# Performance work log

Measured on AMD Instinct MI355X. Metric: run time of the kernel, lower is better.

Reference implementation:

```python
"""Four-layer hybrid bidirectional encoder trunk.

Layer pattern (DEPTH=4): [A+B] -> [C] -> [A+B] -> [C], each token-mixer sub-layer
followed by a ConvFFN channel mixer.
  A: windowed grouped-query attention (|t-s|<=128) with per-head sink logit, banded blocks.
  B: LongNet-style dilated sliding-window attention, head groups (w,d) in
     {(128,1),(512,4),(2048,16)}, keys gathered by stride, group outputs merged by
     softmax-denominator weights.
  C: differential attention (two softmax maps, learned lambda, per-head RMSNorm).
All softmax heads use ALiBi (-m_h*|t-s|). Every sub-layer: sandwich RMSNorm with
adaLN shift/scale (pre) and gate (post) from the conditioning vector c.

Inputs: x (BATCH, SEQ, D_MODEL), c (BATCH, D_MODEL) + stacked per-layer parameters.
Output: (BATCH, SEQ, D_MODEL).
"""
import math
import jax
import jax.numpy as jnp
from jax import lax

D_MODEL = 2048
BATCH = 2
SEQ = 4096
DEPTH = 4

HEAD_DIM = 128
N_MIX_HEADS = D_MODEL // HEAD_DIM
A_Q_HEADS = N_MIX_HEADS // 4
A_KV_HEADS = max(1, A_Q_HEADS // 2)
A_GROUP = A_Q_HEADS // A_KV_HEADS
A_RADIUS = 128
B_PAIRS = ((128, 1), (512, 4), (2048, 16))
B_N_GROUPS = len(B_PAIRS)
B_HEADS_PER_GROUP = (N_MIX_HEADS - A_Q_HEADS) // B_N_GROUPS
B_KV_HEADS = B_HEADS_PER_GROUP
AB_IN_WIDTH = HEAD_DIM * (A_Q_HEADS + 2 * A_KV_HEADS + B_N_GROUPS * B_HEADS_PER_GROUP + 2 * B_KV_HEADS)
AB_OUT_WIDTH = HEAD_DIM * (A_Q_HEADS + B_HEADS_PER_GROUP)
C_HEADS = D_MODEL // (2 * HEAD_DIM)
C_IN_WIDTH = 3 * D_MODEL
D_FF = (D_MODEL * 43 // 16 + 127) // 128 * 128
CONV_WIDTH = 3
QBLOCK = 128
EPS = 1e-6
NEG_INF = -1e30
N_EVEN = (DEPTH + 1) // 2
N_ODD = DEPTH // 2


def rms_norm(x, g):
    xf = x.astype(jnp.float32)
    y = xf * lax.rsqrt(jnp.mean(xf * xf, axis=-1, keepdims=True) + EPS)
    return (y * g.astype(jnp.float32)).astype(x.dtype)


def alibi_slopes(n):
    return 2.0 ** (-8.0 * jnp.arange(1, n + 1, dtype=jnp.float32) / n)


def banded_attention(q, k, v, radius, slopes, step, sink=None):
    """Bidirectional band attention |i-j|<=radius in blocks of `radius` queries.
    q: (Z, L, Hk, G, Dh); k, v: (Z, L, Hk, Dh); slopes/sink: (Hk, G).
    ALiBi distance = step*|i-j|. Returns out (Z, L, Hk, G, Dh), log-denominator (Z, L, Hk, G)."""
    z, length, hk, g, dh = q.shape
    nb = -(-length // radius)
    pad = nb * radius - length
    qb = jnp.pad(q, ((0, 0), (0, pad), (0, 0), (0, 0), (0, 0))).reshape(z, nb, radius, hk, g, dh)
    kv_pad = ((0, 0), (radius, radius + pad), (0, 0), (0, 0))

    def windows(t):
        tb = jnp.pad(t, kv_pad).reshape(z, nb + 2, radius, hk, dh)
        return jnp.concatenate([tb[:, :-2], tb[:, 1:-1], tb[:, 2:]], axis=2)

    kw, vw = windows(k), windows(v)
    s = jnp.einsum('znqhgd,znkhd->znhgqk', qb, kw).astype(jnp.float32) * (dh ** -0.5)
    qpos = jnp.arange(nb * radius).reshape(nb, radius)
    kpos = jnp.arange(nb)[:, None] * radius - radius + jnp.arange(3 * radius)[None, :]
    dist = jnp.abs(kpos[:, None, :] - qpos[:, :, None])
    valid = (dist <= radius) & (kpos >= 0)[:, None, :] & (kpos < length)[:, None, :]
    bias = -(slopes.astype(jnp.float32)[None, :, :, None, None]
             * (step * dist).astype(jnp.float32)[:, None, None])
    s = jnp.where(valid[:, None, None], s + bias, NEG_INF)
    m = s.max(axis=-1)
    if sink is not None:
        sk = sink.astype(jnp.float32)[None, None, :, :, None]
        m = jnp.maximum(m, sk)
    p = jnp.exp(s - m[..., None])
    den = p.sum(axis=-1)
    if sink is not None:
        den = den + jnp.exp(sk - m)
    o = jnp.einsum('znhgqk,znkhd->znqhgd', p.astype(v.dtype), vw).astype(jnp.float32)
    den_t = jnp.transpose(den, (0, 1, 4, 2, 3))
    lse_t = jnp.transpose(m + jnp.log(den), (0, 1, 4, 2, 3))
    o = (o / den_t[..., None]).reshape(z, nb * radius, hk, g, dh)[:, :length]
    lse = lse_t.reshape(z, nb * radius, hk, g)[:, :length]
    return o.astype(q.dtype), lse


def fold_stride(t, d):
    b, s = t.shape[0], t.shape[1]
    rest = t.shape[2:]
    t = jnp.moveaxis(t.reshape((b, s // d, d) + rest), 2, 1)
    return t.reshape((b * d, s // d) + rest)


def unfold_stride(t, d, b):
    l = t.shape[1]
    rest = t.shape[2:]
    t = jnp.moveaxis(t.reshape((b, d, l) + rest), 1, 2)
    return t.reshape((b, l * d) + rest)


def local_dilated_mixer(h, w_in, w_out, sink):
    """Mixers A and B as parallel head groups of one combined projection."""
    b, s, _ = h.shape
    proj = h @ w_in
    sizes = [A_Q_HEADS * HEAD_DIM, A_KV_HEADS * HEAD_DIM, A_KV_HEADS * HEAD_DIM,
             B_N_GROUPS * B_HEADS_PER_GROUP * HEAD_DIM, B_KV_HEADS * HEAD_DIM, B_KV_HEADS * HEAD_DIM]
    idx = [sum(sizes[:i + 1]) for i in range(len(sizes) - 1)]
    qa, ka, va, qb, kb, vb = jnp.split(proj, idx, axis=-1)
    slopes = alibi_slopes(N_MIX_HEADS)

    qa = qa.reshape(b, s, A_KV_HEADS, A_GROUP, HEAD_DIM)
    ka = ka.reshape(b, s, A_KV_HEADS, HEAD_DIM)
    va = va.reshape(b, s, A_KV_HEADS, HEAD_DIM)
    oa, _ = banded_attention(qa, ka, va, A_RADIUS, slopes[:A_Q_HEADS].reshape(A_KV_HEADS, A_GROUP), 1,
                             sink=sink.reshape(A_KV_HEADS, A_GROUP))
    oa = oa.reshape(b, s, A_Q_HEADS * HEAD_DIM)

    qb = qb.reshape(b, s, B_N_GROUPS, B_HEADS_PER_GROUP, HEAD_DIM)
    kb = kb.reshape(b, s, B_KV_HEADS, HEAD_DIM)
    vb = vb.reshape(b, s, B_KV_HEADS, HEAD_DIM)
    outs, lses = [], []
    for gi, (window, dil) in enumerate(B_PAIRS):
        radius = window // (2 * dil)
        start = A_Q_HEADS + gi * B_HEADS_PER_GROUP
        sl = slopes[start:start + B_HEADS_PER_GROUP][:, None]
        o, lse = banded_attention(fold_stride(qb[:, :, gi], dil)[:, :, :, None, :],
                                  fold_stride(kb, dil), fold_stride(vb, dil), radius, sl, dil)
        outs.append(unfold_stride(o[:, :, :, 0], dil, b))
        lses.append(unfold_stride(lse[..., 0], dil, b))
    wts = jax.nn.softmax(jnp.stack(lses, axis=0), axis=0)
    ob = jnp.sum(wts[..., None] * jnp.stack(outs, axis=0).astype(jnp.float32), axis=0)
    ob = ob.astype(h.dtype).reshape(b, s, B_HEADS_PER_GROUP * HEAD_DIM)
    return jnp.concatenate([oa, ob], axis=-1) @ w_out


def diff_attention(h, w_in, w_out, lam_params, subln_g, lambda_init):
    """Mixer C: dense bidirectional differential attention, swept in query blocks."""
    b, s, _ = h.shape
    q, k, v = jnp.split(h @ w_in, 3, axis=-1)
    q = q.reshape(b, s, C_HEADS, 2, HEAD_DIM)
    k = k.reshape(b, s, C_HEADS, 2, HEAD_DIM)
    v = v.reshape(b, s, C_HEADS, 2 * HEAD_DIM)
    lp = lam_params.astype(jnp.float32)
    lam = jnp.exp(jnp.sum(lp[0] * lp[1])) - jnp.exp(jnp.sum(lp[2] * lp[3])) + lambda_init
    slopes = alibi_slopes(C_HEADS)
    nb = s // QBLOCK
    qblocks = jnp.moveaxis(q.reshape(b, nb, QBLOCK, C_HEADS, 2, HEAD_DIM), 1, 0)
    kpos = jnp.arange(s)
    scale = HEAD_DIM ** -0.5

    def block(args):
        qblk, start = args
        sc = jnp.einsum('bqhjd,bkhjd->bhjqk', qblk, k).astype(jnp.float32) * scale
        qpos = start + jnp.arange(QBLOCK)
        dist = jnp.abs(qpos[:, None] - kpos[None, :]).astype(jnp.float32)
        sc = sc - slopes[None, :, None, None, None] * dist
        a = jax.nn.softmax(sc, axis=-1)
        attn = a[:, :, 0] - lam * a[:, :, 1]
        return jnp.einsum('bhqk,bkhe->bqhe', attn.astype(v.dtype), v)

    o = lax.map(block, (qblocks, jnp.arange(nb) * QBLOCK))
    o = jnp.moveaxis(o, 0, 1).reshape(b, s, C_HEADS, 2 * HEAD_DIM)
    o = rms_norm(o, subln_g) * (1.0 - lambda_init)
    return o.reshape(b, s, D_MODEL) @ w_out


def conv_ffn(h, w_up, conv_w, conv_b, w_down):
    """Gated MLP with centred depthwise conv (width 3) on the activated branch."""
    gate, up = jnp.split(h @ w_up, 2, axis=-1)
    gp = jnp.pad(gate, ((0, 0), (1, 1), (0, 0)))
    gate = gp[:, :-2] * conv_w[0] + gp[:, 1:-1] * conv_w[1] + gp[:, 2:] * conv_w[2] + conv_b
    return (jax.nn.gelu(gate, approximate=True) * up) @ w_down


def setup_inputs(seed: int = 0) -> dict:
    key = jax.random.key(seed)
    ks = jax.random.split(key, 16)

    def nrm(k, shape, scale):
        return jax.random.normal(k, shape, jnp.float32) * scale

    return {
        "x": nrm(ks[0], (BATCH, SEQ, D_MODEL), 1.0),
        "c": nrm(ks[1], (BATCH, D_MODEL), 1.0),
        "ada_w": nrm(ks[2], (DEPTH, D_MODEL, 6 * D_MODEL), D_MODEL ** -0.5),
        "ada_b": nrm(ks[3], (DEPTH, 6 * D_MODEL), 0.02),
        "norm_g": 1.0 + nrm(ks[4], (DEPTH, 4, D_MODEL), 0.02),
        "ab_w_in": nrm(ks[5], (N_EVEN, D_MODEL, AB_IN_WIDTH), D_MODEL ** -0.5),
        "ab_w_out": nrm(ks[6], (N_EVEN, AB_OUT_WIDTH, D_MODEL), AB_OUT_WIDTH ** -0.5),
        "a_sink": nrm(ks[7], (N_EVEN, A_Q_HEADS), 0.5),
        "c_w_in": nrm(ks[8], (N_ODD, D_MODEL, C_IN_WIDTH), D_MODEL ** -0.5),
        "c_w_out": nrm(ks[9], (N_ODD, D_MODEL, D_MODEL), D_MODEL ** -0.5),
        "c_lambda": nrm(ks[10], (N_ODD, 4, HEAD_DIM), 0.1),
        "c_subln_g": 1.0 + nrm(ks[11], (N_ODD, 2 * HEAD_DIM), 0.02),
        "ffn_w_up": nrm(ks[12], (DEPTH, D_MODEL, 2 * D_FF), D_MODEL ** -0.5),
        "ffn_conv_w": nrm(ks[13], (DEPTH, CONV_WIDTH, D_FF), CONV_WIDTH ** -0.5),
        "ffn_conv_b": nrm(ks[14], (DEPTH, D_FF), 0.02),
        "ffn_w_down": nrm(ks[15], (DEPTH, D_FF, D_MODEL), D_FF ** -0.5),
    }


def reference(x, c, ada_w, ada_b, norm_g, ab_w_in, ab_w_out, a_sink, c_w_in, c_w_out,
              c_lambda, c_subln_g, ffn_w_up, ffn_conv_w, ffn_conv_b, ffn_w_down):
    cond = jax.nn.silu(c)
    for layer in range(DEPTH):
        mod = cond @ ada_w[layer] + ada_b[layer]
        sh1, sc1, g1, sh2, sc2, g2 = [m[:, None, :] for m in jnp.split(mod, 6, axis=-1)]
        h = rms_norm(x, norm_g[layer, 0]) * (1.0 + sc1) + sh1
        j = layer // 2
        if layer % 2 == 0:
            y = local_dilated_mixer(h, ab_w_in[j], ab_w_out[j], a_sink[j])
        else:
            lambda_init = 0.8 - 0.6 * math.exp(-0.3 * layer)
            y = diff_attention(h, c_w_in[j], c_w_out[j], c_lambda[j], c_subln_g[j], lambda_init)
        x = x + g1 * rms_norm(y, norm_g[layer, 1])
        h = rms_norm(x, norm_g[layer, 2]) * (1.0 + sc2) + sh2
        y = conv_ffn(h, ffn_w_up[layer], ffn_conv_w[layer], ffn_conv_b[layer], ffn_w_down[layer])
        x = x + g2 * rms_norm(y, norm_g[layer, 3])
    return x
```

## Files before the change

### kernel.hip

```cpp
#include <hip/hip_runtime.h>
#include <cstdio>
#include <cstdint>
namespace pg8 {
#define PG8_LAS __attribute__((address_space(3)))
typedef unsigned short bf16_t;
typedef short bf16x8 __attribute__((ext_vector_type(8)));
typedef float f32x4 __attribute__((ext_vector_type(4)));
typedef unsigned u32x4 __attribute__((ext_vector_type(4)));
constexpr int BM = 256, BK = 64, HALF = 128, HTB = HALF * BK * 2  , STAGE_BYTES = 8 * HTB, NXCD = 8, WGM = 8;

__host__ __device__ __forceinline__ int lds_byte(int r, int c) { const int st = (r >> 4) * 2 + (c >> 5), rr = r & 15, cc = c & 31, ob = rr * 64 + cc * 2; return st * 1024 + (ob ^ (((ob >> 9) & 1) << 5)); }
__host__ __device__ __forceinline__ void stage_rc(int b, int& R, int& C) { const int st = b / 1024, sb = b % 1024, swz = sb ^ (((sb >> 9) & 1) << 5); R = (st >> 1) * 16 + swz / 64; C = (st & 1) * 32 + (swz % 64) / 2; }
__host__ __device__ __forceinline__ int perm32(int rho) { const int n = rho >> 4, i = rho & 15; return 8 * (i >> 2) + 4 * n + (i & 3); }

struct Unit { int pm, pn; };
struct Gemm { const bf16_t* A; const bf16_t* Bt; int M, N, K; };

struct StaticOrder {
    int nM, nN, nwg, G, c;
    __host__ __device__ void init(int M, int N, int G_, int c_) { nM = M / BM; nN = N / BM; nwg = nM * nN; G = G_; c = c_; }
    __host__ __device__ bool next(int i, Unit& u) const {
        const long L = (long)i * G + c; if (L >= nwg) return false;
        int wgid = (int)L; { const int q = nwg / NXCD, r = nwg % NXCD, xcd = wgid % NXCD, off = wgid / NXCD; wgid = (xcd < r ? xcd * (q + 1) : r * (q + 1) + (xcd - r) * q) + off; }
        const int nig = WGM * nN, gid = wgid / nig, fm = gid * WGM, gsz = (nM - fm) < WGM ? (nM - fm) : WGM;
// ... 154 lines not shown
        if (!has_next) break;
#pragma unroll
        for (int a = 0; a < 2; ++a)
#pragma unroll
            for (int b = 0; b < 2; ++b)
#pragma unroll
                for (int m = 0; m < 4; ++m)
#pragma unroll
                    for (int n = 0; n < 2; ++n) acc[a][b][m][n] = (f32x4){0.f, 0.f, 0.f, 0.f};
        cur = nxt; cA = nA; cB = nB; ++ui;
        if constexpr (ALIGN_EPI) { if (wr == 1) PG8_BAR; }
    }
    PG8_WAIT_V(0);
    if constexpr (!ALIGN_EPI) { if (wr == 0) PG8_BAR; }
    PG8_BAR;
    if constexpr (Epi::AFTER_DRAIN) { E.fused(acc, cur, wr, wc, fr, fq, lds, wid, lane); S.done(cur); }
#undef PG8_SA
#undef PG8_SB
#undef PG8_STAGE
#undef PG8_LDA
#undef PG8_LDB
#undef PG8_MMA
#undef PG8_WAIT_V
#undef PG8_WAIT_L
#undef PG8_BAR
#undef PG8_SCHED
}
}
namespace att {
typedef unsigned short bf16;
using bf16x8 = __attribute__((ext_vector_type(8))) short;
using s16x4  = __attribute__((ext_vector_type(4))) short;
using f32x16 = __attribute__((ext_vector_type(16))) float;
using u32x4  = __attribute__((ext_vector_type(4))) unsigned;
constexpr int   D = 128, NW = 8, QBLK = 32, KVBLK = 64;
constexpr float SCALE = 0.088388347648318440f;
constexpr float THR = 8.f;
constexpr int SHM_V = KVBLK * D * 2, SHM_K = KVBLK * D * 2, SHM_ATTN = 2 * SHM_V + 2 * SHM_K + NW * 64 * 4;
constexpr float MASKED = -1e30f, M_INIT = -1e28f;
#define KSWZ(row, colB) ((row) * 256 + ((colB) ^ (((row) & 7) << 4)))
#define SBAR() __builtin_amdgcn_sched_barrier(0)
__device__ __forceinline__ int crow(int r, int hi) { return (r & 3) + 8 * (r >> 2) + 4 * hi; }
__device__ __forceinline__ unsigned cvtpk(float lo, float hi) {
  unsigned r; asm volatile("v_cvt_pk_bf16_f32 %0, %1, %2" : "=v"(r) : "v"(lo), "v"(hi)); return r;
}
__device__ __forceinline__ void partialSM(f32x16& p0, f32x16& p1, float& m_reg, float& mn, float& alpha) {
  constexpr float C = SCALE * 1.4426950408889634f;
  float pmax = p0[0];
#pragma unroll
  for (int r = 1; r < 16; ++r) pmax = fmaxf(pmax, p0[r]);
#pragma unroll
  for (int r = 0; r < 16; ++r) pmax = fmaxf(pmax, p1[r]);
  { auto rr = __builtin_amdgcn_permlane32_swap(__float_as_uint(pmax), __float_as_uint(pmax), false, false);
    pmax = fmaxf(__uint_as_float(rr[0]), __uint_as_float(rr[1])); }
  if (__builtin_expect(__all(pmax - m_reg <= THR / SCALE), 1)) { mn = m_reg; alpha = 1.f; }
  else { mn = fmaxf(m_reg, pmax); alpha = __builtin_amdgcn_exp2f((m_reg - mn) * C); m_reg = mn; }
  float mnC = -mn * C;
#pragma unroll
  for (int r = 0; r < 16; ++r) p0[r] = fmaf(p0[r], C, mnC);
#pragma unroll
  for (int r = 0; r < 16; ++r) p1[r] = fmaf(p1[r], C, mnC);
#pragma unroll
  for (int r = 0; r < 16; ++r) p0[r] = __builtin_amdgcn_exp2f(p0[r]);
}
__device__ __forceinline__ void finishSM(f32x16& p0, f32x16& p1, float alpha, float& l_reg, bf16x8& pa0, bf16x8& pa1, bf16x8& pa2, bf16x8& pa3) {
#pragma unroll
  for (int r = 0; r < 16; ++r) p1[r] = __builtin_amdgcn_exp2f(p1[r]);
  float ps = 0;
#pragma unroll
  for (int r = 0; r < 16; ++r) ps += p0[r];
#pragma unroll
  for (int r = 0; r < 16; ++r) ps += p1[r];
  { auto rr = __builtin_amdgcn_permlane32_swap(__float_as_uint(ps), __float_as_uint(ps), false, false);
    ps = __uint_as_float(rr[0]) + __uint_as_float(rr[1]); }
  l_reg = l_reg * alpha + ps;
#define PK4(P, BASE, OUT) do { unsigned a0 = cvtpk(P[BASE + 0], P[BASE + 1]), a1 = cvtpk(P[BASE + 2], P[BASE + 3]);   \
    unsigned b0 = cvtpk(P[BASE + 4], P[BASE + 5]), b1 = cvtpk(P[BASE + 6], P[BASE + 7]);                              \
    auto r0 = __builtin_amdgcn_permlane32_swap(a0, b0, false, false); auto r1 = __builtin_amdgcn_permlane32_swap(a1, b1, false, false); \
    u32x4 w = {r0[0], r1[0], r0[1], r1[1]}; OUT = *reinterpret_cast<bf16x8*>(&w); } while (0)
  PK4(p0, 0, pa0); PK4(p0, 8, pa1); PK4(p1, 0, pa2); PK4(p1, 8, pa3);
#undef PK4
}
template <bool BAND>
__device__ __forceinline__ void qkt(f32x16& p0, f32x16& p1, const bf16* Ks, const bf16x8* qr, int r32, int hi, float dq, float kf0, float nsl, float radius, float Lf) {
#pragma unroll
  for (int r = 0; r < 16; ++r) {
    const float c0 = (float)((r & 3) + 8 * (r >> 2));
    const float d0 = dq - c0, d1 = dq - (c0 + 32.f);
    float b0 = nsl * fabsf(d0), b1 = nsl * fabsf(d1);
    if (BAND) {
      const float ka = kf0 + c0, kb = kf0 + (c0 + 32.f);
      const bool v0 = (fabsf(d0) <= radius) && (ka >= 0.f) && (ka < Lf);
      const bool v1 = (fabsf(d1) <= radius) && (kb >= 0.f) && (kb < Lf);
      b0 = v0 ? b0 : MASKED; b1 = v1 ? b1 : MASKED;
    }
    p0[r] = b0; p1[r] = b1;
  }
#pragma unroll
  for (int d0 = 0; d0 < 8; ++d0) { int cb = (d0 * 16 + hi * 8) * 2;
    bf16x8 b0 = *reinterpret_cast<const bf16x8*>((const char*)Ks + KSWZ(r32, cb));
    bf16x8 b1 = *reinterpret_cast<const bf16x8*>((const char*)Ks + KSWZ(32 + r32, cb));
    p0 = __builtin_amdgcn_mfma_f32_32x32x16_bf16(b0, qr[d0], p0, 0, 0, 0);
    p1 = __builtin_amdgcn_mfma_f32_32x32x16_bf16(b1, qr[d0], p1, 0, 0, 0); }
}
__device__ __forceinline__ int v_st(int k, int c) { const int kk = (k & ~0xC) | ((k & 4) << 1) | ((k & 8) >> 1); return ((kk >> 3) * 4 + (c >> 5)) * 512 + ((kk & 7) * 32 + (c & 31)) * 2; }
__device__ __forceinline__ int v_rd_base(int lane) { return ((lane & 3) << 3) | (((lane >> 2) & 3) << 6) | (((lane >> 4) & 1) << 5) | (((lane >> 5) & 1) << 8); }
constexpr int v_rd_off(int d0, int ks, int half) { return d0 * 512 + ks * 4096 + half * 2048; }
template <int OFF> __device__ __forceinline__ s16x4 tr_read(int vb) {
  s16x4 r; asm volatile("ds_read_b64_tr_b16 %0, %1 offset:%2" : "=&v"(r) : "v"(vb), "i"(OFF) : "memory"); return r;
}
template <int D0> __device__ __forceinline__ void pv_one(f32x16& od, int vb, bf16x8 pa0, bf16x8 pa1, bf16x8 pa2, bf16x8 pa3) {
  const s16x4 l0 = tr_read<v_rd_off(D0, 0, 0)>(vb), h0 = tr_read<v_rd_off(D0, 0, 1)>(vb), l1 = tr_read<v_rd_off(D0, 1, 0)>(vb), h1 = tr_read<v_rd_off(D0, 1, 1)>(vb);
  const s16x4 l2 = tr_read<v_rd_off(D0, 2, 0)>(vb), h2 = tr_read<v_rd_off(D0, 2, 1)>(vb), l3 = tr_read<v_rd_off(D0, 3, 0)>(vb), h3 = tr_read<v_rd_off(D0, 3, 1)>(vb);
  asm volatile("s_waitcnt lgkmcnt(0)" ::: "memory"); SBAR();
#define PK(L, H) (bf16x8){L[0], L[1], L[2], L[3], H[0], H[1], H[2], H[3]}
  od = __builtin_amdgcn_mfma_f32_32x32x16_bf16(pa0, PK(l0, h0), od, 0, 0, 0);
  od = __builtin_amdgcn_mfma_f32_32x32x16_bf16(pa1, PK(l1, h1), od, 0, 0, 0);
  od = __builtin_amdgcn_mfma_f32_32x32x16_bf16(pa2, PK(l2, h2), od, 0, 0, 0);
  od = __builtin_amdgcn_mfma_f32_32x32x16_bf16(pa3, PK(l3, h3), od, 0, 0, 0);
#undef PK
}
__device__ __forceinline__ void pv_d0(f32x16* o, int vb, bf16x8 pa0, bf16x8 pa1, bf16x8 pa2, bf16x8 pa3) {
  pv_one<0>(o[0], vb, pa0, pa1, pa2, pa3); pv_one<1>(o[1], vb, pa0, pa1, pa2, pa3); pv_one<2>(o[2], vb, pa0, pa1, pa2, pa3); pv_one<3>(o[3], vb, pa0, pa1, pa2, pa3);
}

#define ATT_GAS __attribute__((address_space(1)))
struct UnitArgs {
  const ATT_GAS bf16* Q; long ldq;
  const ATT_GAS bf16* K; const ATT_GAS bf16* V; long ldk;
  int q0, L, kt0, nt;
  float nsl, radius, m_init, l_init;
  ATT_GAS float* Of; ATT_GAS bf16* Ob; long ldo;
  ATT_GAS float* lse; long ldl;
};

template <bool BAND, int SDEPTH>
__device__ __forceinline__ void attn_unit(const UnitArgs& a_in, char* lds) {
  UnitArgs a = a_in;
  asm volatile("" : "+s"(a.Q), "+s"(a.ldq), "+s"(a.K), "+s"(a.V), "+s"(a.ldk));
  asm volatile("" : "+s"(a.q0), "+s"(a.L), "+s"(a.kt0), "+s"(a.nt));
  asm volatile("" : "+s"(a.Of), "+s"(a.Ob), "+s"(a.ldo), "+s"(a.lse), "+s"(a.ldl));
  int tid_ = threadIdx.x; asm volatile("" : "+v"(tid_));
  const int tid = tid_, wid = tid >> 6, lane = tid & 63, r32 = lane & 31, hi = lane >> 5;
  bf16* V_lds = (bf16*)lds; bf16* K_lds = (bf16*)(lds + 2 * SHM_V);
  float* ws = (float*)(lds + 2 * SHM_V + 2 * SHM_K) + wid * 64; float* li_l = ws; float* al_l = ws + 32;
  float m_reg = a.m_init, l_reg = a.l_init; f32x16 o[4] = {}; bf16x8 qr[8];
  const ATT_GAS bf16* Qw = a.Q + (long)(wid * QBLK + r32) * a.ldq + hi * 8;
#pragma unroll
  for (int d0 = 0; d0 < 8; ++d0) qr[d0] = *reinterpret_cast<const ATT_GAS bf16x8*>(Qw + d0 * 16);
  const int sr = tid >> 4, sc = (tid & 15) * 8, vst0 = v_st(sr, sc), vst1 = v_st(32 + sr, sc);
  const int vb0 = (int)(uintptr_t)V_lds + v_rd_base(lane);
  const float qf = (float)(a.q0 + wid * QBLK + r32), Lf = (float)a.L, nsl = a.nsl, radius = a.radius;
  const int Lm1 = a.L - 1, kt0 = a.kt0;
  const ATT_GAS bf16* Kp = a.K; const ATT_GAS bf16* Vp = a.V; const long ldk = a.ldk;
  struct { bf16x8 vs0, vs1, ks0, ks1; } sr_[SDEPTH];
  const unsigned lofs = (unsigned)((sr * ldk + sc) * 2);
  const ATT_GAS char* Kc = (const ATT_GAS char*)Kp; const ATT_GAS char* Vc = (const ATT_GAS char*)Vp; const long ldk32 = 32 * ldk * 2, ldk64 = 64 * ldk * 2;
#define SLOAD(i, t) do { if constexpr (BAND) { const int k0_ = (kt0 + (t)) * KVBLK; int ra_ = k0_ + sr, rb_ = k0_ + 32 + sr;                   \
    ra_ = ra_ < 0 ? 0 : (ra_ > Lm1 ? Lm1 : ra_); rb_ = rb_ < 0 ? 0 : (rb_ > Lm1 ? Lm1 : rb_);                                          \
    sr_[i].vs0 = *reinterpret_cast<const ATT_GAS bf16x8*>(&Vp[(long)ra_ * ldk + sc]); sr_[i].vs1 = *reinterpret_cast<const ATT_GAS bf16x8*>(&Vp[(long)rb_ * ldk + sc]); \
    sr_[i].ks0 = *reinterpret_cast<const ATT_GAS bf16x8*>(&Kp[(long)ra_ * ldk + sc]); sr_[i].ks1 = *reinterpret_cast<const ATT_GAS bf16x8*>(&Kp[(long)rb_ * ldk + sc]); } \
  else { const long tb_ = (long)(kt0 + (t)) * ldk64;                                                                                       \
    sr_[i].vs0 = *reinterpret_cast<const ATT_GAS bf16x8*>(Vc + tb_ + lofs); sr_[i].vs1 = *reinterpret_cast<const ATT_GAS bf16x8*>(Vc + tb_ + ldk32 + lofs); \
    sr_[i].ks0 = *reinterpret_cast<const ATT_GAS bf16x8*>(Kc + tb_ + lofs); sr_[i].ks1 = *reinterpret_cast<const ATT_GAS bf16x8*>(Kc + tb_ + ldk32 + lofs); } } while (0)
#define SWRITE(b, i) do { *(bf16x8*)((char*)V_lds + (b) * SHM_V + vst0) = sr_[i].vs0;          \
    *(bf16x8*)((char*)V_lds + (b) * SHM_V + vst1) = sr_[i].vs1; int kc = sc * 2;               \
    *(bf16x8*)((char*)K_lds + (b) * SHM_K + KSWZ(sr, kc)) = sr_[i].ks0;                       \
    *(bf16x8*)((char*)K_lds + (b) * SHM_K + KSWZ(32 + sr, kc)) = sr_[i].ks1; } while (0)
#define SWAIT() do { if constexpr (SDEPTH == 2) asm volatile("s_waitcnt vmcnt(4)" ::: "memory"); else asm volatile("s_waitcnt vmcnt(0)" ::: "memory"); } while (0)
#define RESC(al) do { if (__any((al) < 1.f)) { if (hi == 0) al_l[r32] = (al); asm volatile("s_waitcnt lgkmcnt(0)" ::: "memory"); \
    _Pragma("unroll") for (int d = 0; d < 4; ++d) _Pragma("unroll") for (int r = 0; r < 16; ++r) o[d][r] *= al_l[crow(r, hi)]; } } while (0)
#define QKT(PA, PB, buf, t) do { const float kf0_ = (float)((kt0 + (t)) * KVBLK + 4 * hi); \
    qkt<BAND>(PA, PB, (bf16*)((char*)K_lds + (buf) * SHM_K), qr, r32, hi, qf - kf0_, kf0_, nsl, radius, Lf); } while (0)
  f32x16 pA0, pA1, pB0, pB1; float mnA, mnB, alA, alB; bf16x8 pa0, pa1, pa2, pa3; const int NT = a.nt;
  constexpr int SE = 0, SO = SDEPTH - 1;
  SLOAD(SE, 0); asm volatile("s_waitcnt vmcnt(0)" ::: "memory"); SWRITE(0, SE); __syncthreads();
  QKT(pA0, pA1, 0, 0); partialSM(pA0, pA1, m_reg, mnA, alA);
  SLOAD(SO, 1); if constexpr (SDEPTH == 2) { if (2 < NT) SLOAD(SE, 2); }
  SWAIT(); SWRITE(1, SO); __syncthreads();
  for (int j = 1; j + 1 < NT; j += 2) {
    SBAR(); QKT(pB0, pB1, 1, j);
    finishSM(pA0, pA1, alA, l_reg, pa0, pa1, pa2, pa3); SBAR();
    SLOAD(SO, j + SDEPTH); SBAR();
    pv_d0(o, vb0, pa0, pa1, pa2, pa3); partialSM(pB0, pB1, m_reg, mnB, alB);
    __syncthreads(); SWAIT(); SWRITE(0, SE);
    RESC(alB); __syncthreads();
    SBAR(); QKT(pA0, pA1, 0, j + 1);
    finishSM(pB0, pB1, alB, l_reg, pa0, pa1, pa2, pa3); SBAR();
    if (SDEPTH == 1 || j + 3 < NT) SLOAD(SE, j + 1 + SDEPTH); SBAR();
    pv_d0(o, vb0 + (int)SHM_V, pa0, pa1, pa2, pa3); partialSM(pA0, pA1, m_reg, mnA, alA);
    __syncthreads(); SWAIT(); SWRITE(1, SO);
    RESC(alA); __syncthreads();
  }
  SBAR(); QKT(pB0, pB1, 1, NT - 1);
  finishSM(pA0, pA1, alA, l_reg, pa0, pa1, pa2, pa3); SBAR();
  pv_d0(o, vb0, pa0, pa1, pa2, pa3); partialSM(pB0, pB1, m_reg, mnB, alB);
  __syncthreads(); RESC(alB);
  finishSM(pB0, pB1, alB, l_reg, pa0, pa1, pa2, pa3); SBAR();
  pv_d0(o, vb0 + (int)SHM_V, pa0, pa1, pa2, pa3);
  if (hi == 0) li_l[r32] = l_reg; asm volatile("s_waitcnt lgkmcnt(0)" ::: "memory");
  float rli[16];
#pragma unroll
  for (int r = 0; r < 16; ++r) rli[r] = __builtin_amdgcn_rcpf(li_l[crow(r, hi)]);
  if (a.Of) {
    ATT_GAS float* Ow = a.Of + (long)(wid * QBLK) * a.ldo;
#pragma unroll
    for (int r = 0; r < 16; ++r) { const int orow = crow(r, hi);
#pragma unroll
      for (int d0 = 0; d0 < 4; ++d0) Ow[(long)orow * a.ldo + d0 * 32 + r32] = o[d0][r] * rli[r]; }
  } else {
    ATT_GAS bf16* Ow = a.Ob + (long)(wid * QBLK) * a.ldo;
#pragma unroll
    for (int r = 0; r < 16; ++r) { const int orow = crow(r, hi);
#pragma unroll
      for (int d0 = 0; d0 < 4; ++d0) { const float v = o[d0][r] * rli[r]; Ow[(long)orow * a.ldo + d0 * 32 + r32] = (bf16)(cvtpk(v, v) & 0xffffu); } }
  }
  if (a.lse && hi == 0) a.lse[(long)(wid * QBLK + r32) * a.ldl] = m_reg * SCALE + __logf(l_reg);
  __syncthreads();
#undef SLOAD
#undef SWRITE
#undef SWAIT
#undef RESC
#undef QKT
}
#undef KSWZ
#undef SBAR
}
constexpr int DM = 2048, BATCH = 2, SEQ = 4096, DEPTH = 4, M = BATCH * SEQ;
constexpr int AB_IN = 3584, AB_OUT = 1024, C_IN = 6144, DFF = 5504, UPW = 2 * DFF, MODW = 6 * DM;
constexpr float EPS = 1e-6f;
constexpr int NWAVES = 8;
constexpr size_t MiB = 1u << 20;
constexpr size_t WS_CTL = 0, CTL_ZERO_BYTES = 2 * MiB;
constexpr size_t WS_MOD = 2 * MiB;
constexpr size_t WS_PART = 3 * MiB;
constexpr size_t WS_NRM = 12 * MiB;
constexpr size_t WS_WABIN = 16 * MiB;
constexpr size_t WS_WABOUT = 44 * MiB;
constexpr size_t WS_WCIN = 52 * MiB;
constexpr size_t WS_WCOUT = 100 * MiB;
constexpr size_t WS_WUP = 116 * MiB;
constexpr size_t WS_WDOWN = 288 * MiB;
constexpr size_t WS_H = 376 * MiB;
constexpr size_t WS_PROJ = 408 * MiB;
constexpr size_t WS_ATT = 504 * MiB;
constexpr size_t WS_LSE = WS_ATT + 64 * MiB;
constexpr size_t WS_O = 632 * MiB;
constexpr size_t WS_Y = 664 * MiB;
constexpr size_t WS_GU = 728 * MiB;
constexpr size_t WS_ACT = 900 * MiB;
constexpr size_t WS_END = 986 * MiB;
static_assert(WS_PART + (size_t)DEPTH * 16 * BATCH * MODW * 4 <= WS_WABIN, "ws map");
static_assert(WS_WABIN + (size_t)2 * AB_IN * DM * 2 <= WS_WABOUT && WS_WABOUT + (size_t)2 * DM * AB_OUT * 2 <= WS_WCIN, "ws map");
static_assert(WS_WCIN + (size_t)2 * C_IN * DM * 2 <= WS_WCOUT && WS_WCOUT + (size_t)2 * DM * DM * 2 <= WS_WUP, "ws map");
static_assert(WS_WUP + (size_t)4 * UPW * DM * 2 <= WS_WDOWN && WS_WDOWN + (size_t)4 * DM * DFF * 2 <= WS_H, "ws map");
static_assert(WS_H + (size_t)M * DM * 2 <= WS_PROJ && WS_PROJ + (size_t)M * C_IN * 2 <= WS_ATT && WS_ATT + (size_t)2 * M * DM * 4 <= WS_O, "ws map");
// ... 210 lines not shown
__device__ __forceinline__ void rows_bmerge(Frame& F, const float* OB, const float* LSE, bf16* O) {
    PHASE_IDS();
    for (int m = gw; m < M; m += F.NGW) {
        const int hb = lane >> 4;
        const float e0 = LSE[(size_t)m * 4 + hb], e1 = LSE[((size_t)M + m) * 4 + hb], e2 = LSE[((size_t)2 * M + m) * 4 + hb];
        const float mx = fmaxf(e0, fmaxf(e1, e2));
        float w0 = __expf(e0 - mx), w1 = __expf(e1 - mx), w2 = __expf(e2 - mx); const float inv = 1.f / (w0 + w1 + w2); w0 *= inv; w1 *= inv; w2 *= inv;
        const float* p = OB + (size_t)m * 512 + 8 * lane;
        const f32x4 a0 = *(const f32x4*)p, a1 = *(const f32x4*)(p + 4);
        const f32x4 b0 = *(const f32x4*)(p + (size_t)M * 512), b1 = *(const f32x4*)(p + (size_t)M * 512 + 4);
        const f32x4 c0 = *(const f32x4*)(p + (size_t)2 * M * 512), c1 = *(const f32x4*)(p + (size_t)2 * M * 512 + 4);
        const f32x4 r0 = a0 * w0 + b0 * w1 + c0 * w2, r1 = a1 * w0 + b1 * w1 + c1 * w2;
        v4u o; o.x = pk2(r0.x, r0.y); o.y = pk2(r0.z, r0.w); o.z = pk2(r1.x, r1.y); o.w = pk2(r1.z, r1.w);
        *(v4u*)(O + (size_t)m * AB_OUT + 512 + 8 * lane) = o;
    }
}
__device__ __forceinline__ float gelu_tanh(float v) {
    const float u = 0.7978845608028654f * (v + 0.044715f * v * v * v);
    const float e = __expf(2.f * u);
    const float t = 1.f - 2.f / (e + 1.f);
    return 0.5f * v * (1.f + t);
}
__device__ __forceinline__ void phase_act(Frame& F, const bf16* GU, const float* cw, const float* cb, bf16* ACT) {
    PHASE_IDS();
    constexpr int NC8 = DFF / 8, RB = 8, NRB = M / RB;
    for (int it = blockIdx.x * (NWAVES * 64) + tid; it < NRB * NC8; it += F.G * NWAVES * 64) {
        const int c8 = it % NC8, rb = it / NC8, c = c8 * 8, m0 = rb * RB;
        float w0[8], w1[8], w2[8], bb[8];
#pragma unroll
        for (int i = 0; i < 8; ++i) { w0[i] = cw[c + i]; w1[i] = cw[DFF + c + i]; w2[i] = cw[2 * DFF + c + i]; bb[i] = cb[c + i]; }
        v4u gp, gc, gn;
        if ((m0 % SEQ) == 0) gp = (v4u){0u, 0u, 0u, 0u}; else gp = *(const v4u*)(GU + (size_t)(m0 - 1) * UPW + c);
        gc = *(const v4u*)(GU + (size_t)m0 * UPW + c);
#pragma unroll
        for (int rr = 0; rr < RB; ++rr) {
            const int m = m0 + rr;
            if ((m % SEQ) == SEQ - 1) gn = (v4u){0u, 0u, 0u, 0u}; else gn = *(const v4u*)(GU + (size_t)(m + 1) * UPW + c);
            const v4u up = *(const v4u*)(GU + (size_t)m * UPW + DFF + c);
            float r[8];
#pragma unroll
            for (int q = 0; q < 4; ++q) {
                const float a_lo = w0[2 * q] * bf_lo(gp[q]) + w1[2 * q] * bf_lo(gc[q]) + w2[2 * q] * bf_lo(gn[q]) + bb[2 * q];
                const float a_hi = w0[2 * q + 1] * bf_hi(gp[q]) + w1[2 * q + 1] * bf_hi(gc[q]) + w2[2 * q + 1] * bf_hi(gn[q]) + bb[2 * q + 1];
                r[2 * q] = gelu_tanh(a_lo) * bf_lo(up[q]); r[2 * q + 1] = gelu_tanh(a_hi) * bf_hi(up[q]);
            }
            v4u o; o.x = pk2(r[0], r[1]); o.y = pk2(r[2], r[3]); o.z = pk2(r[4], r[5]); o.w = pk2(r[6], r[7]);
            *(v4u*)(ACT + (size_t)m * DFF + c) = o;
            gp = gc; gc = gn;
        }
    }
}
__device__ __forceinline__ float alibi16(int i) { return exp2f(-0.5f * (float)(i + 1)); }
__device__ __forceinline__ void phase_attn_ab(Frame& F, int jl) {
    const bf16* P = (const bf16*)(F.ws + WS_PROJ); bf16* O = (bf16*)(F.ws + WS_O); float* OB = (float*)(F.ws + WS_ATT); float* LSE = (float*)(F.ws + WS_LSE);
    for (int u = blockIdx.x; u < 512; u += F.G) {
        att::UnitArgs a;
        if (u < 128) {
            const int qb = u % 16, qh = (u / 16) % 4, b = u / 64, q0 = qb * 256; const size_t row0 = (size_t)b * SEQ;
            a.Q = (const GAS bf16*)P + (row0 + q0) * AB_IN + qh * 128; a.ldq = AB_IN;
            a.K = (const GAS bf16*)P + row0 * AB_IN + 512 + (qh >> 1) * 128; a.V = (const GAS bf16*)P + row0 * AB_IN + 768 + (qh >> 1) * 128; a.ldk = AB_IN;
            a.q0 = q0; a.L = SEQ; a.kt0 = q0 / 64 - 2; a.nt = 8;
            a.nsl = -alibi16(qh) / att::SCALE; a.radius = 128.f; a.m_init = F.a_sink[jl * 4 + qh] / att::SCALE; a.l_init = 1.f;
            a.Of = nullptr; a.Ob = (GAS bf16*)O + (row0 + q0) * AB_OUT + qh * 128; a.ldo = AB_OUT; a.lse = nullptr; a.ldl = 0;
        } else {
            const int v = (u - 128) % 128, gi = (u - 128) / 128, dil = gi == 0 ? 1 : (gi == 1 ? 4 : 16), L = SEQ / dil;
            int qb, r, hb, b;
            if (gi == 0) { qb = v % 16; r = 0; hb = (v / 16) % 4; b = v / 64; }
            else if (gi == 1) { qb = v % 4; r = (v / 4) % 4; hb = (v / 16) % 4; b = v / 64; }
            else { qb = 0; r = v % 16; hb = (v / 16) % 4; b = v / 64; }
            const int q0 = qb * 256; const size_t seq0 = (size_t)b * SEQ + r, rowq = seq0 + (size_t)dil * q0;
            a.Q = (const GAS bf16*)P + rowq * AB_IN + 1024 + gi * 512 + hb * 128; a.ldq = (long)dil * AB_IN;
            a.K = (const GAS bf16*)P + seq0 * AB_IN + 2560 + hb * 128; a.V = (const GAS bf16*)P + seq0 * AB_IN + 3072 + hb * 128; a.ldk = (long)dil * AB_IN;
            a.q0 = q0; a.L = L; a.kt0 = q0 / 64 - 1; a.nt = 6;
            a.nsl = -alibi16(4 + gi * 4 + hb) * (float)dil / att::SCALE; a.radius = 64.f; a.m_init = att::M_INIT; a.l_init = 0.f;
            a.Of = (GAS float*)OB + ((size_t)gi * M + rowq) * 512 + hb * 128; a.Ob = nullptr; a.ldo = (long)dil * 512;
            a.lse = (GAS float*)LSE + ((size_t)gi * M + rowq) * 4 + hb; a.ldl = (long)dil * 4;
        }
        att::attn_unit<true, 1>(a, F.ldsg + RING_OFF);
    }
}
__device__ __forceinline__ void phase_cnorm(Frame& F) {
    PHASE_IDS();
    const bf16* P = (const bf16*)(F.ws + WS_PROJ); float* NRM = (float*)(F.ws + WS_NRM);
    for (int it = gw; it < 4096; it += F.NGW) {
        const int tile = it & 63, j = (it >> 6) & 1, h = (it >> 7) & 7, b = (it >> 10) & 1, which = it >> 11;
        const bf16* base = P + ((size_t)b * SEQ + 64 * tile + (lane >> 4)) * C_IN + which * 2048 + h * 256 + j * 128 + (lane & 15) * 8;
        float mx = 0.f;
#pragma unroll 4
        for (int i = 0; i < 16; ++i) {
            const v4u w = *(const v4u*)(base + (size_t)(4 * i) * C_IN);
            float ss = 0.f;
#pragma unroll
            for (int q = 0; q < 4; ++q) { const float a = bf_lo(w[q]), c = bf_hi(w[q]); ss += a * a + c * c; }
            ss += __shfl_xor(ss, 1); ss += __shfl_xor(ss, 2); ss += __shfl_xor(ss, 4); ss += __shfl_xor(ss, 8);
            mx = fmaxf(mx, ss);
        }
        mx = fmaxf(mx, __shfl_xor(mx, 16)); mx = fmaxf(mx, __shfl_xor(mx, 32));
        if (lane == 0) NRM[it] = sqrtf(mx);
    }
}
__device__ __forceinline__ void phase_attn_c(Frame& F, gu32* ctr) {
    PHASE_IDS();
    const bf16* P = (const bf16*)(F.ws + WS_PROJ); float* AT = (float*)(F.ws + WS_ATT); const float* NRM = (const float*)(F.ws + WS_NRM);
    volatile LAS unsigned* slot = (volatile LAS unsigned*)(F.lds + MISC_OFF) + 16;
    for (;;) {
        if (tid == 0) *slot = __hip_atomic_fetch_add(ctr, 1u, __ATOMIC_RELAXED, __HIP_MEMORY_SCOPE_AGENT);
        __syncthreads();
        const int i = __builtin_amdgcn_readfirstlane((int)*slot);
        __syncthreads();
        if (i >= 1024) break;
        const int h = 7 - (i >> 7), qb = i & 15, vh = (i >> 4) & 1, j = (i >> 5) & 1, b = (i >> 6) & 1, q0 = qb * 256; const size_t row0 = (size_t)b * SEQ;
        const float slope = exp2f(-(float)(h + 1));
        const float* QN = NRM + ((b * 8 + h) * 2 + j) * 64; const float* KN = QN + 2048;
        const float qn = fmaxf(fmaxf(QN[4 * qb], QN[4 * qb + 1]), fmaxf(QN[4 * qb + 2], QN[4 * qb + 3]));
        const float ks = fmaxf(fmaxf(KN[4 * qb], KN[4 * qb + 1]), fmaxf(KN[4 * qb + 2], KN[4 * qb + 3]));
        const int klo = 64 * lane, d1 = klo - (q0 + 255), d2 = q0 - (klo + 63), dmin = d1 > 0 ? d1 : (d2 > 0 ? d2 : 0);
        const float bound = att::SCALE * 1.02f * qn * (KN[lane] + ks) - slope * (float)dmin;
        const unsigned long long need = __ballot(bound > -25.f);
        int t_lo = (int)__builtin_ctzll(need), t_hi = 64 - (int)__builtin_clzll(need);
        if ((t_hi - t_lo) & 1) { if (t_lo > 0) --t_lo; else ++t_hi; }
        att::UnitArgs a;
        a.Q = (const GAS bf16*)P + (row0 + q0) * C_IN + h * 256 + j * 128; a.ldq = C_IN;
        a.K = (const GAS bf16*)P + row0 * C_IN + 2048 + h * 256 + j * 128; a.V = (const GAS bf16*)P + row0 * C_IN + 4096 + h * 256 + vh * 128; a.ldk = C_IN;
        a.q0 = q0; a.L = SEQ; a.kt0 = t_lo; a.nt = t_hi - t_lo;
        a.nsl = -slope / att::SCALE; a.radius = 0.f; a.m_init = att::M_INIT; a.l_init = 0.f;
        a.Of = (GAS float*)AT + ((size_t)j * M + row0 + q0) * DM + h * 256 + vh * 128; a.Ob = nullptr; a.ldo = DM; a.lse = nullptr; a.ldl = 0;
        att::attn_unit<false, 2>(a, F.ldsg + RING_OFF);
    }
}

#ifndef ENC_DUP
#define ENC_DUP 0
#endif
#define DUP(bit) for (int rep_ = 0; rep_ < (((ENC_DUP) & (bit)) ? 2 : 1); ++rep_)
constexpr int CW_QUEUE = 8192;
struct Args { const float* in[16]; float* out; unsigned char* ws; };
__global__ void __launch_bounds__(NWAVES * 64, 2) enc_fwd(Args args) {
    extern __shared__ __attribute__((aligned(16))) unsigned char lds[];
    Frame F;
    F.lds = (LAS unsigned char*)lds; F.ldsg = (char*)lds;
    F.tid = threadIdx.x; F.lane = F.tid & 63; F.wave = __builtin_amdgcn_readfirstlane(F.tid >> 6);
    F.G = gridDim.x; F.gw = blockIdx.x * NWAVES + F.wave; F.NGW = F.G * NWAVES;
    F.x = args.in[0]; F.c = args.in[1]; F.ada_w = args.in[2]; F.ada_b = args.in[3]; F.norm_g = args.in[4]; F.ab_w_in = args.in[5]; F.ab_w_out = args.in[6]; F.a_sink = args.in[7];
    F.c_w_in = args.in[8]; F.c_w_out = args.in[9]; F.c_lambda = args.in[10]; F.c_subln_g = args.in[11]; F.w_up = args.in[12]; F.conv_w = args.in[13]; F.conv_b = args.in[14]; F.w_down = args.in[15];
    F.out = args.out; F.ws = args.ws;
    gu32* ctl = (gu32*)(F.ws + WS_CTL);
    for (int u = F.tid; u < (LDS_BYTES - LDSCTL_OFF) / 4; u += NWAVES * 64) ((LAS unsigned*)(F.lds + LDSCTL_OFF))[u] = 0u;
    __syncthreads();
    (void)xcd_barrier_post((unsigned*)(ctl + CW_BAR), (volatile LAS unsigned*)(F.lds + MISC_OFF) + 8);
#define GB() do { unsigned char* wsb_ = args.ws; asm volatile("" : "+s"(wsb_)); XcdBarrier bar_; bar_.bar = (unsigned*)(wsb_ + WS_CTL) + CW_BAR; bar_.x = xb_xcc_id(); \
        bar_.st = (volatile LAS unsigned*)(F.lds + MISC_OFF) + 8; xcd_barrier(bar_); } while (0)
    float* mod = (float*)(F.ws + WS_MOD);
    bf16* H = (bf16*)(F.ws + WS_H); bf16* PROJ = (bf16*)(F.ws + WS_PROJ); bf16* O = (bf16*)(F.ws + WS_O); bf16* Y = (bf16*)(F.ws + WS_Y);
    bf16* GU = (bf16*)(F.ws + WS_GU); bf16* ACT = (bf16*)(F.ws + WS_ACT); float* AT = (float*)(F.ws + WS_ATT);

    DUP(1) p0a_prologue(F);
    GB();
    p0b_modreduce(F);
    GB();
    rows_pre(F, F.x, F.norm_g, mod + 1 * DM, mod + 0 * DM, H);
    GB();

    for (int s = 0; s < 8; ++s) {
        const int l = s >> 1, sub = s & 1, jl = l >> 1, even = !(l & 1);
        const float* modl = mod + (size_t)l * BATCH * MODW;
        {
            pg8::Gemm g; bf16* dst; int N;
            if (sub == 0) { if (even) { N = AB_IN; g.Bt = (const bf16*)(F.ws + WS_WABIN) + (size_t)jl * AB_IN * DM; } else { N = C_IN; g.Bt = (const bf16*)(F.ws + WS_WCIN) + (size_t)jl * C_IN * DM; } dst = PROJ; }
            else { N = UPW; g.Bt = (const bf16*)(F.ws + WS_WUP) + (size_t)l * UPW * DM; dst = GU; }
            g.A = H; g.M = M; g.N = N; g.K = DM;
            pg8::StaticOrder S; S.init(M, N, F.G, (int)blockIdx.x);
            pg8::EpiBf16<0> E{dst, N, nullptr, 0, 0, 1.f};
            DUP(4) pg8::gemm_phase<pg8::EpiBf16<0>, pg8::StaticOrder, true, true>(F.lds + RING_OFF, g, S, E);
        }
        GB();
        if (sub == 0) {
            if (even) { DUP(16) phase_attn_ab(F, jl); GB(); rows_bmerge(F, AT, (const float*)(F.ws + WS_LSE), O); }
            else { phase_cnorm(F); GB(); phase_attn_c(F, ctl + CW_QUEUE + 64 * jl); GB();
                rows_subln(F, AT, AT + (size_t)M * DM, F.c_lambda + (size_t)jl * 4 * 128, F.c_subln_g + (size_t)jl * 256, 0.8f - 0.6f * __expf(-0.3f * (float)l), O); }
        } else phase_act(F, GU, F.conv_w + (size_t)l * 3 * DFF, F.conv_b + (size_t)l * DFF, ACT);
        GB();
        {
            pg8::Gemm g; int K;
            if (sub == 0) { if (even) { K = AB_OUT; g.Bt = (const bf16*)(F.ws + WS_WABOUT) + (size_t)jl * DM * AB_OUT; } else { K = DM; g.Bt = (const bf16*)(F.ws + WS_WCOUT) + (size_t)jl * DM * DM; } g.A = O; }
            else { K = DFF; g.Bt = (const bf16*)(F.ws + WS_WDOWN) + (size_t)l * DM * DFF; g.A = ACT; }
            g.M = M; g.N = DM; g.K = K;
            pg8::StaticOrder S; S.init(M, DM, F.G, (int)blockIdx.x);
            pg8::EpiBf16<0> E{Y, DM, nullptr, 0, 0, 1.f};
            DUP(8) pg8::gemm_phase<pg8::EpiBf16<0>, pg8::StaticOrder, false, true>(F.lds + RING_OFF, g, S, E);
        }
        GB();
        {
            const float* xs = (s == 0) ? F.x : F.out;
            if (sub == 0) rows_post(F, Y, xs, F.out, modl + 2 * DM, F.norm_g + ((size_t)l * 4 + 1) * DM, F.norm_g + ((size_t)l * 4 + 2) * DM, modl + 4 * DM, modl + 3 * DM, H, true);
            else { const int ln = l + 1 < DEPTH ? l + 1 : l; const float* modn = mod + (size_t)ln * BATCH * MODW;
                rows_post(F, Y, xs, F.out, modl + 5 * DM, F.norm_g + ((size_t)l * 4 + 3) * DM, F.norm_g + ((size_t)ln * 4 + 0) * DM, modn + 1 * DM, modn + 0 * DM, H, l + 1 < DEPTH); }
        }
        if (s < 7) GB();
    }
#undef GB
}
// ... 20 lines not shown
```

Measured before the change: 5.042 ms.

## Tighten diff-attention key-tile pruning bound and simplify off-diagonal ALiBi bias

The norm pre-pass now reads Q and K together and also records a per-tile minimum diagonal score (q·k scaled). The key-tile pruning bound in the differential-attention phase uses this self-score instead of a second K-norm term, which narrows the range of key tiles each query block visits, and tiles overlapping the diagonal are always kept. Separately, QK^T bias setup skips the abs() and mask logic for tiles lying entirely on one side of the query window, replacing it with a linear FMA. The tighter bound depends on a heuristic margin (-0.05, threshold -25), so it could drop tiles whose contribution is not negligible.

```diff
diff --git a/kernel.hip b/kernel.hip
--- a/kernel.hip
+++ b/kernel.hip
@@ -260,7 +260,12 @@
 #undef PK4
 }
 template <bool BAND>
-__device__ __forceinline__ void qkt(f32x16& p0, f32x16& p1, const bf16* Ks, const bf16x8* qr, int r32, int hi, float dq, float kf0, float nsl, float radius, float Lf) {
+__device__ __forceinline__ void qkt(f32x16& p0, f32x16& p1, const bf16* Ks, const bf16x8* qr, int r32, int hi, float dq, float kf0, float nsl, float radius, float Lf, int side) {
+  if (!BAND && side != 0) {
+    const float ns = side > 0 ? nsl : -nsl, t = ns * dq;
+#pragma unroll
+    for (int r = 0; r < 16; ++r) { const float c0 = (float)((r & 3) + 8 * (r >> 2)); p0[r] = fmaf(ns, -c0, t); p1[r] = fmaf(ns, -(c0 + 32.f), t); }
+  } else
 #pragma unroll
   for (int r = 0; r < 16; ++r) {
     const float c0 = (float)((r & 3) + 8 * (r >> 2));
@@ -329,7 +334,7 @@
   const int sr = tid >> 4, sc = (tid & 15) * 8, vst0 = v_st(sr, sc), vst1 = v_st(32 + sr, sc);
   const int vb0 = (int)(uintptr_t)V_lds + v_rd_base(lane);
   const float qf = (float)(a.q0 + wid * QBLK + r32), Lf = (float)a.L, nsl = a.nsl, radius = a.radius;
-  const int Lm1 = a.L - 1, kt0 = a.kt0;
+  const int Lm1 = a.L - 1, kt0 = a.kt0, qw0 = a.q0 + __builtin_amdgcn_readfirstlane(wid) * QBLK;
   const ATT_GAS bf16* Kp = a.K; const ATT_GAS bf16* Vp = a.V; const long ldk = a.ldk;
   struct { bf16x8 vs0, vs1, ks0, ks1; } sr_[SDEPTH];
   const unsigned lofs = (unsigned)((sr * ldk + sc) * 2);
@@ -348,8 +353,9 @@
 #define SWAIT() do { if constexpr (SDEPTH == 2) asm volatile("s_waitcnt vmcnt(4)" ::: "memory"); else asm volatile("s_waitcnt vmcnt(0)" ::: "memory"); } while (0)
 #define RESC(al) do { if (__any((al) < 1.f)) { if (hi == 0) al_l[r32] = (al); asm volatile("s_waitcnt lgkmcnt(0)" ::: "memory"); \
     _Pragma("unroll") for (int d = 0; d < 4; ++d) _Pragma("unroll") for (int r = 0; r < 16; ++r) o[d][r] *= al_l[crow(r, hi)]; } } while (0)
-#define QKT(PA, PB, buf, t) do { const float kf0_ = (float)((kt0 + (t)) * KVBLK + 4 * hi); \
-    qkt<BAND>(PA, PB, (bf16*)((char*)K_lds + (buf) * SHM_K), qr, r32, hi, qf - kf0_, kf0_, nsl, radius, Lf); } while (0)
+#define QKT(PA, PB, buf, t) do { const int k0_ = (kt0 + (t)) * KVBLK; const float kf0_ = (float)(k0_ + 4 * hi); \
+    const int side_ = (k0_ + KVBLK - 1 < qw0) ? 1 : ((k0_ > qw0 + QBLK - 1) ? -1 : 0); \
+    qkt<BAND>(PA, PB, (bf16*)((char*)K_lds + (buf) * SHM_K), qr, r32, hi, qf - kf0_, kf0_, nsl, radius, Lf, side_); } while (0)
   f32x16 pA0, pA1, pB0, pB1; float mnA, mnB, alA, alB; bf16x8 pa0, pa1, pa2, pa3; const int NT = a.nt;
   constexpr int SE = 0, SO = SDEPTH - 1;
   SLOAD(SE, 0); asm volatile("s_waitcnt vmcnt(0)" ::: "memory"); SWRITE(0, SE); __syncthreads();
@@ -726,21 +732,23 @@
 __device__ __forceinline__ void phase_cnorm(Frame& F) {
     PHASE_IDS();
     const bf16* P = (const bf16*)(F.ws + WS_PROJ); float* NRM = (float*)(F.ws + WS_NRM);
-    for (int it = gw; it < 4096; it += F.NGW) {
-        const int tile = it & 63, j = (it >> 6) & 1, h = (it >> 7) & 7, b = (it >> 10) & 1, which = it >> 11;
-        const bf16* base = P + ((size_t)b * SEQ + 64 * tile + (lane >> 4)) * C_IN + which * 2048 + h * 256 + j * 128 + (lane & 15) * 8;
-        float mx = 0.f;
+    for (int it = gw; it < 2048; it += F.NGW) {
+        const int tile = it & 63, j = (it >> 6) & 1, h = (it >> 7) & 7, b = (it >> 10) & 1;
+        const bf16* base = P + ((size_t)b * SEQ + 64 * tile + (lane >> 4)) * C_IN + h * 256 + j * 128 + (lane & 15) * 8;
+        float mq = 0.f, mk = 0.f, ms = 3.0e38f;
 #pragma unroll 4
         for (int i = 0; i < 16; ++i) {
-            const v4u w = *(const v4u*)(base + (size_t)(4 * i) * C_IN);
-            float ss = 0.f;
-#pragma unroll
-            for (int q = 0; q < 4; ++q) { const float a = bf_lo(w[q]), c = bf_hi(w[q]); ss += a * a + c * c; }
-            ss += __shfl_xor(ss, 1); ss += __shfl_xor(ss, 2); ss += __shfl_xor(ss, 4); ss += __shfl_xor(ss, 8);
-            mx = fmaxf(mx, ss);
+            const v4u wq = *(const v4u*)(base + (size_t)(4 * i) * C_IN), wk = *(const v4u*)(base + (size_t)(4 * i) * C_IN + 2048);
+            float sq = 0.f, sk = 0.f, dt = 0.f;
+#pragma unroll
+            for (int q = 0; q < 4; ++q) { const float a = bf_lo(wq[q]), c = bf_hi(wq[q]), e = bf_lo(wk[q]), g = bf_hi(wk[q]); sq += a * a + c * c; sk += e * e + g * g; dt += a * e + c * g; }
+#pragma unroll
+            for (int o = 1; o < 16; o <<= 1) { sq += __shfl_xor(sq, o); sk += __shfl_xor(sk, o); dt += __shfl_xor(dt, o); }
+            mq = fmaxf(mq, sq); mk = fmaxf(mk, sk); ms = fminf(ms, dt);
         }
-        mx = fmaxf(mx, __shfl_xor(mx, 16)); mx = fmaxf(mx, __shfl_xor(mx, 32));
-        if (lane == 0) NRM[it] = sqrtf(mx);
+        mq = fmaxf(mq, __shfl_xor(mq, 16)); mq = fmaxf(mq, __shfl_xor(mq, 32)); mk = fmaxf(mk, __shfl_xor(mk, 16)); mk = fmaxf(mk, __shfl_xor(mk, 32));
+        ms = fminf(ms, __shfl_xor(ms, 16)); ms = fminf(ms, __shfl_xor(ms, 32));
+        if (lane == 0) { NRM[it] = sqrtf(mq); NRM[2048 + it] = sqrtf(mk); NRM[4096 + it] = att::SCALE * ms; }
     }
 }
 __device__ __forceinline__ void phase_attn_c(Frame& F, gu32* ctr) {
@@ -756,11 +764,12 @@
         const int h = 7 - (i >> 7), qb = i & 15, vh = (i >> 4) & 1, j = (i >> 5) & 1, b = (i >> 6) & 1, q0 = qb * 256; const size_t row0 = (size_t)b * SEQ;
         const float slope = exp2f(-(float)(h + 1));
         const float* QN = NRM + ((b * 8 + h) * 2 + j) * 64; const float* KN = QN + 2048;
+        const float* SS = QN + 4096;
         const float qn = fmaxf(fmaxf(QN[4 * qb], QN[4 * qb + 1]), fmaxf(QN[4 * qb + 2], QN[4 * qb + 3]));
-        const float ks = fmaxf(fmaxf(KN[4 * qb], KN[4 * qb + 1]), fmaxf(KN[4 * qb + 2], KN[4 * qb + 3]));
+        const float smin = fminf(fminf(SS[4 * qb], SS[4 * qb + 1]), fminf(SS[4 * qb + 2], SS[4 * qb + 3])) - 0.05f;
         const int klo = 64 * lane, d1 = klo - (q0 + 255), d2 = q0 - (klo + 63), dmin = d1 > 0 ? d1 : (d2 > 0 ? d2 : 0);
-        const float bound = att::SCALE * 1.02f * qn * (KN[lane] + ks) - slope * (float)dmin;
-        const unsigned long long need = __ballot(bound > -25.f);
+        const float bound = att::SCALE * 1.02f * qn * KN[lane] - slope * (float)dmin;
+        const unsigned long long need = __ballot((bound - smin > -25.f) || (dmin == 0));
         int t_lo = (int)__builtin_ctzll(need), t_hi = 64 - (int)__builtin_clzll(need);
         if ((t_hi - t_lo) & 1) { if (t_lo > 0) --t_lo; else ++t_hi; }
         att::UnitArgs a;
```

Result: faster. 4.928 ms (-2.3%).
